# Kernel tuning notes

Hardware: AMD Instinct MI355X
Metric: run time of the kernel (lower is better)

The kernel has to match this reference:

```python
"""One inference step (1 layer) of a hybrid decoder: parallel gated token mixers
(causal chunked spatial-gating MLP + short gated convolution), cross-attention into
256 memory tokens, squared-ReLU MLP, pre-RMSNorm, final RMSNorm.

Inputs:
  x_prompt    (BATCH, SEQ, D_MODEL)          new sequences, positions 0..SEQ-1
  x_sample    (DEC_BATCH, DEC_SEQ, D_MODEL)  new tokens at positions PAST_LEN..PAST_LEN+DEC_SEQ-1
  state_conv  (DEPTH, DEC_BATCH, CONV_W-1, B_WIDTH)          last 2 pre-conv rows (C * xin)
  cache_mem_k (DEPTH, DEC_BATCH, N_MEM, X_HEADS, X_HEAD_DIM) memory keys
  cache_mem_v (DEPTH, DEC_BATCH, N_MEM, X_HEADS, X_HEAD_DIM) memory values
  mem_prompt  (BATCH, N_MEM, D_MODEL)        memory tokens of the prompt group
  followed by the learned weights (leading DEPTH axis).

Returns the tuple
  (y_prompt      (BATCH, SEQ, D_MODEL),
   y_sample      (DEC_BATCH, DEC_SEQ, D_MODEL),
   mem_k_prompt  (DEPTH, BATCH, N_MEM, X_HEADS, X_HEAD_DIM),
   mem_v_prompt  (DEPTH, BATCH, N_MEM, X_HEADS, X_HEAD_DIM),
   conv_prompt   (DEPTH, BATCH, CONV_W-1, B_WIDTH),
   conv_sample   (DEPTH, DEC_BATCH, CONV_W-1, B_WIDTH),
   chunk_v_sample(DEPTH, DEC_BATCH, DEC_SEQ, A_WIDTH))
"""
import jax, jax.numpy as jnp
from jax import lax
import numpy as np

D_MODEL = 2048
BATCH = 4
SEQ = 2048
DEPTH = 1
DEC_BATCH = 128
DEC_SEQ = 8

CHUNK = 128
A_WIDTH = 1024
A_GROUPS = 4
A_GROUP_DIM = A_WIDTH // A_GROUPS
B_WIDTH = 1024
CONV_W = 3
N_MEM = 256
X_HEADS = 4
X_HEAD_DIM = D_MODEL // X_HEADS
D_FF = 4 * D_MODEL
EPS = 1e-6
IN_WIDTHS = (A_WIDTH, A_WIDTH, B_WIDTH, B_WIDTH, B_WIDTH, D_MODEL, D_MODEL)
IN_WIDTH = sum(IN_WIDTHS)
IN_SPLITS = tuple(int(s) for s in np.cumsum(IN_WIDTHS)[:-1])


def rmsnorm(x, g):
    xf = x.astype(jnp.float32)
    r = lax.rsqrt(jnp.mean(xf * xf, axis=-1, keepdims=True) + EPS)
    return (xf * r).astype(x.dtype) * g


def layernorm(x, g, b):
    xf = x.astype(jnp.float32)
    mu = jnp.mean(xf, axis=-1, keepdims=True)
    var = jnp.mean(jnp.square(xf - mu), axis=-1, keepdims=True)
    return ((xf - mu) * lax.rsqrt(var + EPS)).astype(x.dtype) * g + b


def chunk_spatial_gate(u, v, w_s, b_s):
    """u * (tril(W_s) v + b) within chunks of CHUNK positions.
    u, v: (N, T, A_WIDTH); T is a multiple of CHUNK, or T < CHUNK (first rows of a new chunk).
    w_s: (A_GROUPS, CHUNK, CHUNK); b_s: (A_GROUPS, CHUNK)."""
    n, t, _ = v.shape
    L = CHUNK if t % CHUNK == 0 else t
    nc = t // L
    mask = jnp.tril(jnp.ones((L, L), dtype=bool))
    ws = jnp.where(mask, w_s[:, :L, :L], 0).astype(v.dtype)
    vc = v.reshape(n, nc, L, A_GROUPS, A_GROUP_DIM)
    z = jnp.einsum("gts,bcsgd->bctgd", ws, vc) + b_s[:, :L].T[None, None, :, :, None]
    return u * z.reshape(n, t, A_WIDTH)


def causal_dwconv(p, prev, w):
    """Depthwise causal conv of width CONV_W. p: (N, T, W); prev: (N, CONV_W-1, W); w: (CONV_W, W)."""
    t = p.shape[1]
    xp = jnp.concatenate([prev, p], axis=1)
    y = sum(w[k] * xp[:, k:k + t] for k in range(CONV_W))
    return y, xp[:, t:]


def mem_kv(mem, g_mem, w_k, w_v):
    n = mem.shape[0]
    mn = rmsnorm(mem, g_mem)
    k = (mn @ w_k).reshape(n, N_MEM, X_HEADS, X_HEAD_DIM)
    v = (mn @ w_v).reshape(n, N_MEM, X_HEADS, X_HEAD_DIM)
    return k, v


def cross_attn(hn, k, v, w_q, w_xo):
    n, t, _ = hn.shape
    q = (hn @ w_q).reshape(n, t, X_HEADS, X_HEAD_DIM)
    s = jnp.einsum("bthd,bmhd->bhtm", q, k).astype(jnp.float32) * (X_HEAD_DIM ** -0.5)
    p = jax.nn.softmax(s, axis=-1).astype(v.dtype)
    o = jnp.einsum("bhtm,bmhd->bthd", p, v).reshape(n, t, D_MODEL)
    return o @ w_xo


def layer(x, conv_prev, k_mem, v_mem, norm_mix_g, w_in, ln_v_g, ln_v_b, w_spatial, b_spatial,
          conv_w, w_branch_a, w_branch_b, w_mix_out, norm_x_g, w_q, w_x_out, norm_mlp_g, w_up, w_down):
    xn = rmsnorm(x, norm_mix_g)
    u, v, bg, cg, xin, ga, gb = jnp.split(xn @ w_in, IN_SPLITS, axis=-1)
    v = layernorm(v, ln_v_g, ln_v_b)
    y_a = chunk_spatial_gate(u, v, w_spatial, b_spatial)
    conv, conv_state = causal_dwconv(cg * xin, conv_prev, conv_w)
    y_b = bg * conv
    merged = jax.nn.sigmoid(ga) * (y_a @ w_branch_a) + jax.nn.sigmoid(gb) * (y_b @ w_branch_b)
    h = x + merged @ w_mix_out
    h = h + cross_attn(rmsnorm(h, norm_x_g), k_mem, v_mem, w_q, w_x_out)
    h = h + jnp.square(jax.nn.relu(rmsnorm(h, norm_mlp_g) @ w_up)) @ w_down
    return h, v, conv_state


def setup_inputs(seed: int = 0) -> dict:
    key = jax.random.key(seed)
    ks = jax.random.split(key, 32)
    f32 = jnp.float32

    def nrm(k, shape, scale=1.0):
        return jax.random.normal(k, shape, f32) * scale

    def gain(k, shape):
        return 1.0 + 0.1 * jax.random.normal(k, shape, f32)

    return {
        "x_prompt": nrm(ks[0], (BATCH, SEQ, D_MODEL)),
        "x_sample": nrm(ks[1], (DEC_BATCH, DEC_SEQ, D_MODEL)),
        "state_conv": nrm(ks[2], (DEPTH, DEC_BATCH, CONV_W - 1, B_WIDTH)),
        "cache_mem_k": nrm(ks[3], (DEPTH, DEC_BATCH, N_MEM, X_HEADS, X_HEAD_DIM)),
        "cache_mem_v": nrm(ks[4], (DEPTH, DEC_BATCH, N_MEM, X_HEADS, X_HEAD_DIM)),
        "mem_prompt": nrm(ks[5], (BATCH, N_MEM, D_MODEL)),
        "norm_mix_g": gain(ks[6], (DEPTH, D_MODEL)),
        "w_in": nrm(ks[7], (DEPTH, D_MODEL, IN_WIDTH), D_MODEL ** -0.5),
        "ln_v_g": gain(ks[8], (DEPTH, A_WIDTH)),
        "ln_v_b": nrm(ks[9], (DEPTH, A_WIDTH), 0.02),
        "w_spatial": nrm(ks[10], (DEPTH, A_GROUPS, CHUNK, CHUNK), CHUNK ** -0.5),
        "b_spatial": gain(ks[11], (DEPTH, A_GROUPS, CHUNK)),
        "conv_w": nrm(ks[12], (DEPTH, CONV_W, B_WIDTH), CONV_W ** -0.5),
        "w_branch_a": nrm(ks[13], (DEPTH, A_WIDTH, D_MODEL), A_WIDTH ** -0.5),
        "w_branch_b": nrm(ks[14], (DEPTH, B_WIDTH, D_MODEL), B_WIDTH ** -0.5),
        "w_mix_out": nrm(ks[15], (DEPTH, D_MODEL, D_MODEL), D_MODEL ** -0.5),
        "norm_x_g": gain(ks[16], (DEPTH, D_MODEL)),
        "norm_mem_g": gain(ks[17], (DEPTH, D_MODEL)),
        "w_q": nrm(ks[18], (DEPTH, D_MODEL, D_MODEL), D_MODEL ** -0.5),
        "w_k": nrm(ks[19], (DEPTH, D_MODEL, D_MODEL), D_MODEL ** -0.5),
        "w_v": nrm(ks[20], (DEPTH, D_MODEL, D_MODEL), D_MODEL ** -0.5),
        "w_x_out": nrm(ks[21], (DEPTH, D_MODEL, D_MODEL), D_MODEL ** -0.5),
        "norm_mlp_g": gain(ks[22], (DEPTH, D_MODEL)),
        "w_up": nrm(ks[23], (DEPTH, D_MODEL, D_FF), D_MODEL ** -0.5),
        "w_down": nrm(ks[24], (DEPTH, D_FF, D_MODEL), D_FF ** -0.5),
        "norm_final_g": gain(ks[25], (D_MODEL,)),
    }


def reference(x_prompt, x_sample, state_conv, cache_mem_k, cache_mem_v, mem_prompt,
              norm_mix_g, w_in, ln_v_g, ln_v_b, w_spatial, b_spatial, conv_w,
              w_branch_a, w_branch_b, w_mix_out, norm_x_g, norm_mem_g, w_q, w_k, w_v,
              w_x_out, norm_mlp_g, w_up, w_down, norm_final_g):
    hp, hs = x_prompt, x_sample
    mem_k_list, mem_v_list, conv_p_list, conv_s_list, chunk_v_list = [], [], [], [], []
    for l in range(DEPTH):
        lp = (norm_mix_g[l], w_in[l], ln_v_g[l], ln_v_b[l], w_spatial[l], b_spatial[l], conv_w[l],
              w_branch_a[l], w_branch_b[l], w_mix_out[l], norm_x_g[l], w_q[l], w_x_out[l],
              norm_mlp_g[l], w_up[l], w_down[l])
        k_p, v_p = mem_kv(mem_prompt, norm_mem_g[l], w_k[l], w_v[l])
        zero_prev = jnp.zeros((hp.shape[0], CONV_W - 1, B_WIDTH), hp.dtype)
        hp, _, conv_p = layer(hp, zero_prev, k_p, v_p, *lp)
        hs, v_s, conv_s = layer(hs, state_conv[l], cache_mem_k[l], cache_mem_v[l], *lp)
        mem_k_list.append(k_p)
        mem_v_list.append(v_p)
        conv_p_list.append(conv_p)
        conv_s_list.append(conv_s)
        chunk_v_list.append(v_s)
    y_prompt = rmsnorm(hp, norm_final_g)
    y_sample = rmsnorm(hs, norm_final_g)
    mem_k_prompt = jnp.stack(mem_k_list, axis=0)
    mem_v_prompt = jnp.stack(mem_v_list, axis=0)
    conv_prompt = jnp.stack(conv_p_list, axis=0)
    conv_sample = jnp.stack(conv_s_list, axis=0)
    chunk_v_sample = jnp.stack(chunk_v_list, axis=0)
    return (y_prompt, y_sample, mem_k_prompt, mem_v_prompt, conv_prompt, conv_sample, chunk_v_sample)
```

## Files before the change

### kernel.hip

```cpp
#include <hip/hip_runtime.h>
#include <hip/hip_cooperative_groups.h>
#include <cstdio>
#include <cstdint>
namespace cg = cooperative_groups;

#define LAS __attribute__((address_space(3)))
typedef unsigned short bf16_t;
typedef short bf16x8 __attribute__((ext_vector_type(8)));
typedef float f32x4 __attribute__((ext_vector_type(4)));
typedef float f32x2 __attribute__((ext_vector_type(2)));
typedef unsigned u32x4 __attribute__((ext_vector_type(4)));
typedef unsigned u32x2 __attribute__((ext_vector_type(2)));

constexpr int DM = 2048, MP = 8192, MS = 1024, MT = MP + MS  ;
constexpr int NIN = 9216, FF = 8192, NMEM = 256, XH = 4, XD = 512;
constexpr int C_U = 0, C_V = 1024, C_BG = 2048, C_CG = 3072, C_XIN = 4096, C_GA = 5120, C_GB = 7168;
constexpr float EPS = 1e-6f, QSCALE = 0.04419417382415922f  ;
constexpr size_t O_Y = 0, O_MK = 18874368, O_MV = 20971520, O_CP = 23068672, O_CS = 23076864, O_CV = 23339008;
constexpr size_t MiB = 1u << 20;
constexpr size_t WS_CTL = 0, CTL_BYTES = 1 * MiB;
constexpr size_t WS_WIN = 2 * MiB;
constexpr size_t WS_WA = 54 * MiB, WS_WB = 58 * MiB;
constexpr size_t WS_WMIX = 62 * MiB, WS_WQ = 70 * MiB, WS_WXO = 78 * MiB;
constexpr size_t WS_WUP = 86 * MiB;
// ... 92 lines not shown
    const char* cA = cur.A; const char* cB = cur.B;
    PG8_STAGE(PG8_SB(0, 0), cB, voffB); PG8_STAGE(PG8_SB(0, 1), cB + hstepB, voffB); PG8_STAGE(PG8_SA(0, 0), cA, voffA); PG8_STAGE(PG8_SA(0, 1), cA + hstepA, voffA);
    if (wr == 1) PG8_BAR;
    PG8_WAIT_V(2); PG8_BAR;
    PG8_STAGE(PG8_SB(1, 0), cB + kstep, voffB); PG8_STAGE(PG8_SA(1, 0), cA + kstep, voffA); PG8_STAGE(PG8_SB(1, 1), cB + hstepB + kstep, voffB);
    PG8_WAIT_V(6); PG8_BAR;
    for (;;) {
        const bool has_next = S.next(ui + 1, nxt);
        int nt = cur.nkt; asm volatile("" : "+s"(nt));
        const char* nA = has_next ? nxt.A : cA; const char* nB = has_next ? nxt.B : cB;
        for (int t = 0; t < nt; t += 2) {
            const bool last = (t == nt - 2);
            const char* a1 = cA + (size_t)(t + 1) * kstep;
            const char* a2 = last ? nA : cA + (size_t)(t + 2) * kstep; const char* b2 = last ? nB : cB + (size_t)(t + 2) * kstep;
            const char* a3 = a2 + kstep; const char* b3 = b2 + kstep;
            PG8_LDB(B0, 0, 0); PG8_LDB(B1, 0, 1); PG8_SCHED; PG8_LDA(At, 0, 0); PG8_STAGE(PG8_SA(1, 1), a1 + hstepA, voffA);
            PG8_WAIT_V(8); PG8_WAIT_L(0); PG8_BAR; PG8_MMA(0, 0, At, B0); PG8_MMA(0, 1, At, B1); PG8_BAR; PG8_SCHED;
            PG8_LDA(At, 0, 1); PG8_STAGE(PG8_SB(0, 0), b2, voffB); PG8_STAGE(PG8_SB(0, 1), b2 + hstepB, voffB); PG8_STAGE(PG8_SA(0, 0), a2, voffA);
            PG8_WAIT_V(8); PG8_WAIT_L(0); PG8_BAR; PG8_MMA(1, 0, At, B0); PG8_MMA(1, 1, At, B1); PG8_BAR; PG8_SCHED;
            PG8_LDB(B0, 1, 0); PG8_LDB(B1, 1, 1); PG8_SCHED; PG8_LDA(At, 1, 0); PG8_STAGE(PG8_SA(0, 1), a2 + hstepA, voffA);
            PG8_WAIT_V(8); PG8_WAIT_L(0); PG8_BAR; PG8_MMA(0, 0, At, B0); PG8_MMA(0, 1, At, B1); PG8_BAR; PG8_SCHED;
            PG8_LDA(At, 1, 1); PG8_STAGE(PG8_SB(1, 0), b3, voffB); PG8_STAGE(PG8_SB(1, 1), b3 + hstepB, voffB); PG8_STAGE(PG8_SA(1, 0), a3, voffA);
            PG8_WAIT_V(8); PG8_WAIT_L(0); PG8_BAR; PG8_MMA(1, 0, At, B0); PG8_MMA(1, 1, At, B1); PG8_BAR; PG8_SCHED;
        }
        if constexpr (ALIGN_EPI) { if (wr == 0) PG8_BAR; }
        if constexpr (!Epi::AFTER_DRAIN) { E(acc, cur, wr, wc, fr, fq); }
        if (!has_next) break;
#pragma unroll
        for (int a = 0; a < 2; ++a)
#pragma unroll
// ... 72 lines not shown
    __device__ __forceinline__ bool next(int i, Unit& u) const {
        if (!tail) { const int L = i * G + c; if (L >= 288) return false; int pm, pn; rect_order(L, 36, 8, pm, pn);
            u.A = A + (size_t)pm * atile; u.B = B + (size_t)pn * btile; u.orow = pm * BM; u.ocol = pn * BM; u.aux = 0; u.nkt = NT; return true; }
        const int vcu = (c & 7) * 32 + (c >> 3);
        if (i == 0) { const int pm = vcu >> 3, pn = vcu & 7; u.A = A + (size_t)pm * atile; u.B = B + (size_t)pn * btile; u.orow = pm * BM; u.ocol = pn * BM; u.aux = 0; u.nkt = NT; return true; }
        if (i == 1) { const int t = vcu >> 3, s = vcu & 7, pm = 32 + (t >> 3), pn = t & 7, nk = NT >> 3;
            u.A = A + (size_t)pm * atile + (size_t)(s * nk) * (BK * 2); u.B = B + (size_t)pn * btile + (size_t)(s * nk) * (BK * 2);
            u.orow = (t >> 3) * BM; u.ocol = pn * BM; u.aux = 1 + s; u.nkt = nk; return true; }
        return false;
    }
};
#define EPI_ROWS_BEGIN _Pragma("unroll") for (int ai = 0; ai < 2; ++ai) _Pragma("unroll") for (int m = 0; m < 4; ++m) { const int rl = ai * HALF + wr * 64 + m * 16 + fr;
#define EPI_ROWS_END }

struct EpiIn {
    static constexpr bool PERM = true, AFTER_DRAIN = false;
    bf16_t* P1; float* memk; float* memv; bf16_t* KP; bf16_t* VPT;
    __device__ __forceinline__ void operator()(const f32x4 (&acc)[2][2][4][2], const Unit& u, int wr, int wc, int fr, int fq) const {
        const int cl0 = wc * 32 + 8 * fq;
        if (u.aux == 0) {
            EPI_ROWS_BEGIN
                bf16_t* rowp = P1 + (size_t)(u.orow + rl) * NIN + u.ocol + cl0;
#pragma unroll
                for (int bj = 0; bj < 2; ++bj) { const f32x4 v0 = acc[ai][bj][m][0], v1 = acc[ai][bj][m][1];
                    u32x4 w; w.x = cvt_pk_bf16(v0[0], v0[1]); w.y = cvt_pk_bf16(v0[2], v0[3]); w.z = cvt_pk_bf16(v1[0], v1[1]); w.w = cvt_pk_bf16(v1[2], v1[3]);
                    *(u32x4*)(rowp + bj * HALF) = w; }
            EPI_ROWS_END
        } else {
            const bool isV = u.ocol >= DM; const int cb = u.ocol - (isV ? DM : 0) + cl0;
            float* fo = isV ? memv : memk;
            EPI_ROWS_BEGIN
                const int row = u.orow + rl;
#pragma unroll
                for (int bj = 0; bj < 2; ++bj) { const f32x4 v0 = acc[ai][bj][m][0], v1 = acc[ai][bj][m][1]; const int col = cb + bj * HALF;
                    *(f32x4*)(fo + (size_t)row * DM + col) = v0; *(f32x4*)(fo + (size_t)row * DM + col + 4) = v1;
                    u32x4 w; w.x = cvt_pk_bf16(v0[0], v0[1]); w.y = cvt_pk_bf16(v0[2], v0[3]); w.z = cvt_pk_bf16(v1[0], v1[1]); w.w = cvt_pk_bf16(v1[2], v1[3]);
                    if (!isV) { *(u32x4*)(KP + (size_t)row * DM + col) = w; }
                    else { bf16_t* vp = VPT + ((size_t)(row >> 8) * DM + col) * 256 + (row & 255);
                        vp[0 * 256] = (bf16_t)(w.x & 0xffff); vp[1 * 256] = (bf16_t)(w.x >> 16); vp[2 * 256] = (bf16_t)(w.y & 0xffff); vp[3 * 256] = (bf16_t)(w.y >> 16);
                        vp[4 * 256] = (bf16_t)(w.z & 0xffff); vp[5 * 256] = (bf16_t)(w.z >> 16); vp[6 * 256] = (bf16_t)(w.w & 0xffff); vp[7 * 256] = (bf16_t)(w.w >> 16); } }
            EPI_ROWS_END
        }
    }
};
struct EpiSp {
    static constexpr bool PERM = true, AFTER_DRAIN = false;
    const bf16_t* P1; const float* bsp; bf16_t* YA;
    __device__ __forceinline__ void operator()(const f32x4 (&acc)[2][2][4][2], const Unit& u, int wr, int wc, int fr, int fq) const {
        const int g = u.ocol >> 8, cl0 = wc * 32 + 8 * fq;
#pragma unroll
        for (int ai = 0; ai < 2; ++ai) if (ai == u.aux) {
#pragma unroll
            for (int m = 0; m < 4; ++m) { const int t = wr * 64 + m * 16 + fr; const int row = u.orow + t; const float bs = bsp[g * 128 + t];
#pragma unroll
                for (int bj = 0; bj < 2; ++bj) { const int col = u.ocol + bj * HALF + cl0;
                    const u32x4 uw = *(const u32x4*)(P1 + (size_t)row * NIN + C_U + col); float uf[8]; unpack8(uw, uf);
                    const f32x4 v0 = acc[ai][bj][m][0], v1 = acc[ai][bj][m][1];
                    u32x4 w; w.x = cvt_pk_bf16(uf[0] * (v0[0] + bs), uf[1] * (v0[1] + bs)); w.y = cvt_pk_bf16(uf[2] * (v0[2] + bs), uf[3] * (v0[3] + bs));
                    w.z = cvt_pk_bf16(uf[4] * (v1[0] + bs), uf[5] * (v1[1] + bs)); w.w = cvt_pk_bf16(uf[6] * (v1[2] + bs), uf[7] * (v1[3] + bs));
                    *(u32x4*)(YA + (size_t)row * 1024 + col) = w; } }
        }
    }
};
struct EpiGA {
    static constexpr bool PERM = false, AFTER_DRAIN = false;
    const bf16_t* P1; float* TMP;
    __device__ __forceinline__ void operator()(const f32x4 (&acc)[2][2][4][2], const Unit& u, int wr, int wc, int fr, int fq) const {
        EPI_ROWS_BEGIN
            const int row = u.orow + rl;
#pragma unroll
            for (int bj = 0; bj < 2; ++bj)
#pragma unroll
                for (int n = 0; n < 2; ++n) { const int col = u.ocol + bj * HALF + wc * 32 + 16 * n + 4 * fq;
                    const u32x2 gw = *(const u32x2*)(P1 + (size_t)row * NIN + C_GA + col); const f32x4 v = acc[ai][bj][m][n];
                    f32x4 o; o[0] = sigmoidf_(bf_lo(gw.x)) * v[0]; o[1] = sigmoidf_(bf_hi(gw.x)) * v[1]; o[2] = sigmoidf_(bf_lo(gw.y)) * v[2]; o[3] = sigmoidf_(bf_hi(gw.y)) * v[3];
                    *(f32x4*)(TMP + (size_t)row * DM + col) = o; }
        EPI_ROWS_END
    }
};
struct EpiGB {
    static constexpr bool PERM = true, AFTER_DRAIN = false;
    const bf16_t* P1; const float* TMP; bf16_t* MRG;
    __device__ __forceinline__ void operator()(const f32x4 (&acc)[2][2][4][2], const Unit& u, int wr, int wc, int fr, int fq) const {
        const int cl0 = wc * 32 + 8 * fq;
        EPI_ROWS_BEGIN
            const int row = u.orow + rl;
#pragma unroll
            for (int bj = 0; bj < 2; ++bj) { const int col = u.ocol + bj * HALF + cl0;
                const u32x4 gw = *(const u32x4*)(P1 + (size_t)row * NIN + C_GB + col); float gf[8]; unpack8(gw, gf);
                const f32x4 t0 = *(const f32x4*)(TMP + (size_t)row * DM + col), t1 = *(const f32x4*)(TMP + (size_t)row * DM + col + 4);
                const f32x4 v0 = acc[ai][bj][m][0], v1 = acc[ai][bj][m][1];
                u32x4 w; w.x = cvt_pk_bf16(t0[0] + sigmoidf_(gf[0]) * v0[0], t0[1] + sigmoidf_(gf[1]) * v0[1]); w.y = cvt_pk_bf16(t0[2] + sigmoidf_(gf[2]) * v0[2], t0[3] + sigmoidf_(gf[3]) * v0[3]);
                w.z = cvt_pk_bf16(t1[0] + sigmoidf_(gf[4]) * v1[0], t1[1] + sigmoidf_(gf[5]) * v1[1]); w.w = cvt_pk_bf16(t1[2] + sigmoidf_(gf[6]) * v1[2], t1[3] + sigmoidf_(gf[7]) * v1[3]);
                *(u32x4*)(MRG + (size_t)row * DM + col) = w; }
        EPI_ROWS_END
    }
};
struct EpiRes {
    static constexpr bool PERM = false, AFTER_DRAIN = false;
    const float* resA; const float* resB; int split; float* out;
    __device__ __forceinline__ void operator()(const f32x4 (&acc)[2][2][4][2], const Unit& u, int wr, int wc, int fr, int fq) const {
        const float* rbase = (u.orow < split) ? resA + (size_t)u.orow * DM : resB + (size_t)(u.orow - split) * DM;
        float* obase = out + (size_t)u.orow * DM;
        EPI_ROWS_BEGIN
#pragma unroll
            for (int bj = 0; bj < 2; ++bj)
#pragma unroll
                for (int n = 0; n < 2; ++n) { const size_t off = (size_t)rl * DM + u.ocol + bj * HALF + wc * 32 + 16 * n + 4 * fq;
                    const f32x4 r = *(const f32x4*)(rbase + off); *(f32x4*)(obase + off) = r + acc[ai][bj][m][n]; }
        EPI_ROWS_END
    }
};
template <int MODE  > struct EpiBf {
    static constexpr bool PERM = true, AFTER_DRAIN = false;
    bf16_t* O; int ldc; float scale;
    __device__ __forceinline__ void operator()(const f32x4 (&acc)[2][2][4][2], const Unit& u, int wr, int wc, int fr, int fq) const {
        const int cl0 = wc * 32 + 8 * fq;
        EPI_ROWS_BEGIN
            bf16_t* rowp = O + (size_t)(u.orow + rl) * ldc + u.ocol + cl0;
#pragma unroll
            for (int bj = 0; bj < 2; ++bj) { f32x4 v0 = acc[ai][bj][m][0], v1 = acc[ai][bj][m][1];
                if (MODE == 0) { v0 = v0 * scale; v1 = v1 * scale; }
                else {
#pragma unroll
                    for (int e = 0; e < 4; ++e) { const float a = fmaxf(v0[e], 0.f), b = fmaxf(v1[e], 0.f); v0[e] = a * a; v1[e] = b * b; } }
                u32x4 w; w.x = cvt_pk_bf16(v0[0], v0[1]); w.y = cvt_pk_bf16(v0[2], v0[3]); w.z = cvt_pk_bf16(v1[0], v1[1]); w.w = cvt_pk_bf16(v1[2], v1[3]);
                *(u32x4*)(rowp + bj * HALF) = w; }
        EPI_ROWS_END
    }
};
struct EpiSoftmax {
    static constexpr bool PERM = true, AFTER_DRAIN = true;
    bf16_t* PS;
    __device__ __forceinline__ void fused(f32x4 (&acc)[2][2][4][2], const Unit& u, int wr, int wc, int fr, int fq, LAS unsigned char* lds, int wid, int lane) const {
        LAS f32x2* X = (LAS f32x2*)lds;
        float mxl[2][4];
        EPI_ROWS_BEGIN
            float mx = -3.0e38f;
#pragma unroll
            for (int bj = 0; bj < 2; ++bj)
#pragma unroll
                for (int n = 0; n < 2; ++n) { const f32x4 v = acc[ai][bj][m][n]; mx = fmaxf(mx, fmaxf(fmaxf(v[0], v[1]), fmaxf(v[2], v[3]))); }
            mx = fmaxf(mx, __shfl_xor(mx, 16)); mx = fmaxf(mx, __shfl_xor(mx, 32));
            float s = 0.f;
#pragma unroll
            for (int bj = 0; bj < 2; ++bj)
#pragma unroll
// ... 11 lines not shown
            const f32x2 a = X[rl * 4 + 0], b = X[rl * 4 + 1], c = X[rl * 4 + 2], d = X[rl * 4 + 3];
            const float M = fmaxf(fmaxf(a.x, b.x), fmaxf(c.x, d.x));
            const float L = a.y * __expf(a.x - M) + b.y * __expf(b.x - M) + c.y * __expf(c.x - M) + d.y * __expf(d.x - M);
            const float f = __expf(mxl[ai][m] - M) / L;
            bf16_t* rowp = PS + (size_t)(u.orow + rl) * 256 + cl0;
#pragma unroll
            for (int bj = 0; bj < 2; ++bj) { const f32x4 v0 = acc[ai][bj][m][0] * f, v1 = acc[ai][bj][m][1] * f;
                u32x4 w; w.x = cvt_pk_bf16(v0[0], v0[1]); w.y = cvt_pk_bf16(v0[2], v0[3]); w.z = cvt_pk_bf16(v1[0], v1[1]); w.w = cvt_pk_bf16(v1[2], v1[3]);
                *(u32x4*)(rowp + bj * HALF) = w; }
        EPI_ROWS_END
        LDS_WAIT(); __builtin_amdgcn_s_barrier(); asm volatile("" ::: "memory");
    }
};

template <class Base> struct EpiTail {
    static constexpr bool PERM = Base::PERM, AFTER_DRAIN = false;
    Base base; float* part;
    __device__ __forceinline__ void operator()(const f32x4 (&acc)[2][2][4][2], const Unit& u, int wr, int wc, int fr, int fq) const {
        if (u.aux == 0) { base(acc, u, wr, wc, fr, fq); return; }
        float* pb = part + (size_t)(u.aux - 1) * (MS * DM) + (size_t)u.orow * DM + u.ocol;
        EPI_ROWS_BEGIN
#pragma unroll
            for (int bj = 0; bj < 2; ++bj)
#pragma unroll
                for (int n = 0; n < 2; ++n) { const int col = PERM ? (bj * HALF + wc * 32 + 8 * fq + 4 * n) : (bj * HALF + wc * 32 + 16 * n + 4 * fq);
                    *(f32x4*)(pb + (size_t)rl * DM + col) = acc[ai][bj][m][n]; }
        EPI_ROWS_END
    }
};
}

// ... 63 lines not shown

struct Frame {
    LAS unsigned char* lds;
    int tid, lane, wave, G, bx;
    float* out; unsigned char* ws;
};
typedef const float* cfp_t;
__device__ __forceinline__ const float* karg_in(int i) {
    asm volatile("" : "+s"(i));
    const __attribute__((address_space(4))) cfp_t* ka = (const __attribute__((address_space(4))) cfp_t*)__builtin_amdgcn_kernarg_segment_ptr();
    return ka[i];
}
#define IN(i) karg_in(i)
#define WSP(T, off) ((T*)(F.ws + (off)))

__device__ __forceinline__ void p0_transpose_item(const float* W, int K, int N, bf16_t* WT, int row_off, LAS float* scr, int item, int lane) {
    const int nblk = N / 32, kb = item / nblk, nb = item % nblk, k0 = 64 * kb, n0 = 32 * nb;
#pragma unroll 8
    for (int i = 0; i < 32; ++i) { const int kk = 2 * i + (lane >> 5); scr[kk * 33 + (lane & 31)] = W[(size_t)(k0 + kk) * N + n0 + (lane & 31)]; }
    LDS_WAIT(); asm volatile("" ::: "memory");
    const int c = lane & 7;
#pragma unroll
    for (int j = 0; j < 4; ++j) { const int n = (lane >> 3) + 8 * j; const LAS float* s = scr + (8 * c) * 33 + n;
        u32x4 o; o.x = cvt_pk_bf16(s[0 * 33], s[1 * 33]); o.y = cvt_pk_bf16(s[2 * 33], s[3 * 33]); o.z = cvt_pk_bf16(s[4 * 33], s[5 * 33]); o.w = cvt_pk_bf16(s[6 * 33], s[7 * 33]);
        *(u32x4*)(WT + (size_t)(row_off + n0 + n) * K + k0 + 8 * c) = o; }
    LDS_WAIT(); asm volatile("" ::: "memory");
}
template <bool OUT_F32> __device__ __forceinline__ void rms_row(const float* xrow, const float* g, void* orow, int lane) {
    const f32x4* xr = (const f32x4*)xrow + lane; f32x4 v[8]; float ss = 0.f;
#pragma unroll
    for (int j = 0; j < 8; ++j) { v[j] = xr[64 * j]; ss += (v[j].x * v[j].x + v[j].y * v[j].y) + (v[j].z * v[j].z + v[j].w * v[j].w); }
    const float r = rsqrtf(wave_sum(ss) * (1.f / DM) + EPS);
    const f32x4* gr = (const f32x4*)g + lane;
#pragma unroll
    for (int j = 0; j < 8; ++j) { const f32x4 gg = gr[64 * j]; const f32x4 o = v[j] * r * gg;
        if (OUT_F32) ((f32x4*)orow)[lane + 64 * j] = o;
        else { u32x2 w; w.x = cvt_pk_bf16(o.x, o.y); w.y = cvt_pk_bf16(o.z, o.w); ((u32x2*)orow)[lane + 64 * j] = w; } }
}

__device__ __forceinline__ void phase_prologue(Frame& F) {
    LAS float* scr = (LAS float*)(F.lds + F.wave * 16384);
    const int gw = F.bx * NWAVES + F.wave, NGW = F.G * NWAVES;
    constexpr int I_IN = 32 * 288, I_SQ = 32 * 64, I_BR = 16 * 64, I_UP = 32 * 256, I_DN = 128 * 64;
    constexpr int NITEMS = I_IN + 5 * I_SQ + 2 * I_BR + I_UP + I_DN;
    bf16_t* WIN = WSP(bf16_t, WS_WIN);
    for (int it = gw; it < NITEMS; it += NGW) {
        int r = it;
        if (r < I_IN) { p0_transpose_item(IN(7), DM, NIN, WIN, 0, scr, r, F.lane); continue; } r -= I_IN;
        if (r < I_SQ) { p0_transpose_item(IN(19), DM, DM, WIN, NIN, scr, r, F.lane); continue; } r -= I_SQ;
        if (r < I_SQ) { p0_transpose_item(IN(20), DM, DM, WIN, NIN + DM, scr, r, F.lane); continue; } r -= I_SQ;
        if (r < I_SQ) { p0_transpose_item(IN(15), DM, DM, WSP(bf16_t, WS_WMIX), 0, scr, r, F.lane); continue; } r -= I_SQ;
        if (r < I_SQ) { p0_transpose_item(IN(18), DM, DM, WSP(bf16_t, WS_WQ), 0, scr, r, F.lane); continue; } r -= I_SQ;
        if (r < I_SQ) { p0_transpose_item(IN(21), DM, DM, WSP(bf16_t, WS_WXO), 0, scr, r, F.lane); continue; } r -= I_SQ;
        if (r < I_BR) { p0_transpose_item(IN(13), 1024, DM, WSP(bf16_t, WS_WA), 0, scr, r, F.lane); continue; } r -= I_BR;
        if (r < I_BR) { p0_transpose_item(IN(14), 1024, DM, WSP(bf16_t, WS_WB), 0, scr, r, F.lane); continue; } r -= I_BR;
        if (r < I_UP) { p0_transpose_item(IN(23), DM, FF, WSP(bf16_t, WS_WUP), 0, scr, r, F.lane); continue; } r -= I_UP;
        p0_transpose_item(IN(24), FF, DM, WSP(bf16_t, WS_WDN), 0, scr, r, F.lane);
    }
    bf16_t* XN = WSP(bf16_t, WS_XN);
    for (int m = gw; m < MT + 1024; m += NGW) {
        const float* src = m < MP ? IN(0) + (size_t)m * DM : (m < MT ? IN(1) + (size_t)(m - MP) * DM : IN(5) + (size_t)(m - MT) * DM);
        rms_row<false>(src, m < MT ? IN(6) : IN(17), XN + (size_t)m * DM, F.lane);
    }
    bf16_t* WS = WSP(bf16_t, WS_WSP);
    for (int i = F.bx * 512 + F.tid; i < 4 * 128 * 128; i += F.G * 512) { const int t = (i >> 7) & 127, s = i & 127; const float w = (s <= t) ? IN(10)[i] : 0.f; WS[i] = (bf16_t)(cvt_pk_bf16(w, 0.f) & 0xffff); }
}

__device__ __forceinline__ void phase_mixprep(Frame& F) {
    const bf16_t* P1 = WSP(bf16_t, WS_P1);
    {
        bf16_t* YB = WSP(bf16_t, WS_YB); const float* cw = IN(12); const float* st = IN(2);
        for (int it = F.bx * 512 + F.tid; it < MT * 128; it += F.G * 512) {
            const int row = it >> 7, c0 = (it & 127) * 8;
            const bf16_t* pr = P1 + (size_t)row * NIN;
            float cg[8], xi[8], p0[8], p1[8], p2[8], bg[8];
            unpack8(*(const u32x4*)(pr + C_CG + c0), cg); unpack8(*(const u32x4*)(pr + C_XIN + c0), xi); unpack8(*(const u32x4*)(pr + C_BG + c0), bg);
#pragma unroll
            for (int e = 0; e < 8; ++e) p0[e] = cg[e] * xi[e];
            int pos, b; const bool prompt = row < MP;
            if (prompt) { pos = row & 2047; b = row >> 11; } else { pos = (row - MP) & 7; b = (row - MP) >> 3; }
            if (pos >= 1) { unpack8(*(const u32x4*)(pr - NIN + C_CG + c0), cg); unpack8(*(const u32x4*)(pr - NIN + C_XIN + c0), xi);
#pragma unroll
                for (int e = 0; e < 8; ++e) p1[e] = cg[e] * xi[e]; }
            else if (prompt) {
#pragma unroll
                for (int e = 0; e < 8; ++e) p1[e] = 0.f; }
            else { const f32x4 a = *(const f32x4*)(st + ((size_t)b * 2 + 1) * 1024 + c0), c = *(const f32x4*)(st + ((size_t)b * 2 + 1) * 1024 + c0 + 4);
                p1[0] = a.x; p1[1] = a.y; p1[2] = a.z; p1[3] = a.w; p1[4] = c.x; p1[5] = c.y; p1[6] = c.z; p1[7] = c.w; }
            if (pos >= 2) { unpack8(*(const u32x4*)(pr - 2 * NIN + C_CG + c0), cg); unpack8(*(const u32x4*)(pr - 2 * NIN + C_XIN + c0), xi);
#pragma unroll
                for (int e = 0; e < 8; ++e) p2[e] = cg[e] * xi[e]; }
            else if (prompt) {
#pragma unroll
                for (int e = 0; e < 8; ++e) p2[e] = 0.f; }
            else { const int sr = (pos == 1) ? 1 : 0; const f32x4 a = *(const f32x4*)(st + ((size_t)b * 2 + sr) * 1024 + c0), c = *(const f32x4*)(st + ((size_t)b * 2 + sr) * 1024 + c0 + 4);
                p2[0] = a.x; p2[1] = a.y; p2[2] = a.z; p2[3] = a.w; p2[4] = c.x; p2[5] = c.y; p2[6] = c.z; p2[7] = c.w; }
            float y[8];
#pragma unroll
            for (int e = 0; e < 8; ++e) y[e] = bg[e] * (cw[c0 + e] * p2[e] + cw[1024 + c0 + e] * p1[e] + cw[2048 + c0 + e] * p0[e]);
            u32x4 w; w.x = cvt_pk_bf16(y[0], y[1]); w.y = cvt_pk_bf16(y[2], y[3]); w.z = cvt_pk_bf16(y[4], y[5]); w.w = cvt_pk_bf16(y[6], y[7]);
            *(u32x4*)(YB + (size_t)row * 1024 + c0) = w;
            const int tail = prompt ? 2046 : 6;
            if (pos >= tail) { float* o = F.out + (prompt ? O_CP : O_CS) + ((size_t)b * 2 + (pos - tail)) * 1024 + c0;
                *(f32x4*)o = (f32x4){p0[0], p0[1], p0[2], p0[3]}; *(f32x4*)(o + 4) = (f32x4){p0[4], p0[5], p0[6], p0[7]}; }
        }
    }
    {
        const float* lg = IN(8); const float* lb = IN(9); const float* wsp = IN(10); const float* bsp = IN(11);
        bf16_t* YA = WSP(bf16_t, WS_YA);
        const int gw = F.bx * NWAVES + F.wave, NGW = F.G * NWAVES;
        for (int sq = gw; sq < 128; sq += NGW) {
            const int row0 = MP + sq * 8;
            float mu[8], rs[8];
#pragma unroll
            for (int t = 0; t < 8; ++t) {
                const bf16_t* pr = P1 + (size_t)(row0 + t) * NIN + C_V + 8 * F.lane;
// ... 22 lines not shown
                    for (int e = 0; e < 8; ++e) vl[t][e] = (a[e] - mu[t]) * rs[t] * gg[e] + bb[e];
                    float* o = F.out + O_CV + (size_t)(sq * 8 + t) * 1024 + c0;
                    *(f32x4*)o = (f32x4){vl[t][0], vl[t][1], vl[t][2], vl[t][3]}; *(f32x4*)(o + 4) = (f32x4){vl[t][4], vl[t][5], vl[t][6], vl[t][7]};
                }
#pragma unroll
                for (int t = 0; t < 8; ++t) {
                    float z[8]; const float bs = bsp[g * 128 + t];
#pragma unroll
                    for (int e = 0; e < 8; ++e) z[e] = bs;
#pragma unroll
                    for (int s = 0; s < 8; ++s) if (s <= t) { const float w = wsp[(size_t)g * 16384 + t * 128 + s];
#pragma unroll
                        for (int e = 0; e < 8; ++e) z[e] += w * vl[s][e]; }
                    float uf[8]; unpack8(*(const u32x4*)(P1 + (size_t)(row0 + t) * NIN + C_U + c0), uf);
                    u32x4 w; w.x = cvt_pk_bf16(uf[0] * z[0], uf[1] * z[1]); w.y = cvt_pk_bf16(uf[2] * z[2], uf[3] * z[3]); w.z = cvt_pk_bf16(uf[4] * z[4], uf[5] * z[5]); w.w = cvt_pk_bf16(uf[6] * z[6], uf[7] * z[7]);
                    *(u32x4*)(YA + (size_t)(row0 + t) * 1024 + c0) = w;
                }
            }
        }
    }
    {
        const float* lg = IN(8); const float* lb = IN(9);
        bf16_t* VT = WSP(bf16_t, WS_VT);
        LAS bf16_t* T = (LAS bf16_t*)F.lds;
        for (int un = F.bx; un < 256; un += F.G) {
            const int chunk = un >> 2, g = un & 3;
            const bool mine = ((F.lane >> 5) == (g & 1));
            const int cm = 256 * g + 8 * (F.lane & 31);
            float gg[8], bb[8];
            { const f32x4 a = *(const f32x4*)(lg + cm), b = *(const f32x4*)(lg + cm + 4), c = *(const f32x4*)(lb + cm), d = *(const f32x4*)(lb + cm + 4);
              gg[0] = a.x; gg[1] = a.y; gg[2] = a.z; gg[3] = a.w; gg[4] = b.x; gg[5] = b.y; gg[6] = b.z; gg[7] = b.w;
// ... 147 lines not shown
#define SEAM() do { xcd_barrier(xbar); int t_ = threadIdx.x; asm volatile("" : "+v"(t_)); F.tid = t_; F.lane = t_ & 63; } while (0)
#ifndef PHASE_MASK
#define PHASE_MASK 0xffffffffu
#endif
#define PH(k) ((PHASE_MASK >> (k)) & 1u)
    using namespace pg8;
    const char* XN = (const char*)(F.ws + WS_XN);
    const bool tail = (F.G == 256);

    if (PH(0)) phase_prologue(F);
    SEAM0();
    if (PH(1)) {
        SchedIn S{XN, (const char*)(F.ws + WS_WIN), F.G, F.bx};
        EpiIn E{WSP(bf16_t, WS_P1), F.out + O_MK, F.out + O_MV, WSP(bf16_t, WS_KP), WSP(bf16_t, WS_VPT)};
        gemm_phase<EpiIn, SchedIn, true>(F.lds, DM, DM, S, E);
    }
    SEAM();
    if (PH(2)) phase_mixprep(F);
    SEAM();
    if (PH(3)) {
        SchedSp S{(const char*)(F.ws + WS_WSP), (const char*)(F.ws + WS_VT), F.G, F.bx};
        EpiSp E{WSP(bf16_t, WS_P1), IN(11), WSP(bf16_t, WS_YA)};
        gemm_phase<EpiSp, SchedSp, true>(F.lds, 128, 128, S, E);
    }
    SEAM();
    if (PH(4)) {
        SchedRect S{(const char*)(F.ws + WS_YA), (const char*)(F.ws + WS_WA), (size_t)BM * 1024 * 2, (size_t)BM * 1024 * 2, 36, 8, F.G, F.bx, 16};
        EpiGA E{WSP(bf16_t, WS_P1), WSP(float, WS_TMP)};
        gemm_phase<EpiGA, SchedRect, true>(F.lds, 1024, 1024, S, E);
    }
    SEAM();
    if (PH(5)) {
        SchedRect S{(const char*)(F.ws + WS_YB), (const char*)(F.ws + WS_WB), (size_t)BM * 1024 * 2, (size_t)BM * 1024 * 2, 36, 8, F.G, F.bx, 16};
        EpiGB E{WSP(bf16_t, WS_P1), WSP(float, WS_TMP), WSP(bf16_t, WS_MRG)};
        gemm_phase<EpiGB, SchedRect, true>(F.lds, 1024, 1024, S, E);
    }
    SEAM();
    if (PH(6)) {
        SchedTail S{(const char*)(F.ws + WS_MRG), (const char*)(F.ws + WS_WMIX), (size_t)BM * DM * 2, (size_t)BM * DM * 2, 32, F.G, F.bx, tail};
        EpiTail<EpiRes> E{{IN(0), IN(1), MP, WSP(float, WS_H1)}, WSP(float, WS_PART)};
        gemm_phase<EpiTail<EpiRes>, SchedTail, true>(F.lds, DM, DM, S, E);
    }
    SEAM();
    phase_rms<false>(F, WSP(float, WS_H1), IN(16), WSP(bf16_t, WS_XN), tail ? WSP(float, WS_PART) : nullptr, IN(1), WSP(float, WS_H1) + (size_t)MP * DM);
    SEAM();
    if (PH(7)) {
        SchedTail S{XN, (const char*)(F.ws + WS_WQ), (size_t)BM * DM * 2, (size_t)BM * DM * 2, 32, F.G, F.bx, tail};
        EpiTail<EpiBf<0>> E{{WSP(bf16_t, WS_Q), DM, QSCALE}, WSP(float, WS_PART)};
        gemm_phase<EpiTail<EpiBf<0>>, SchedTail, true>(F.lds, DM, DM, S, E);
    }
// ... 12 lines not shown
        gemm_phase<EpiBf<0>, SchedO, true>(F.lds, 256, 256, S, E);
    }
    SEAM();
    if (PH(10)) {
        SchedTail S{(const char*)(F.ws + WS_O), (const char*)(F.ws + WS_WXO), (size_t)BM * DM * 2, (size_t)BM * DM * 2, 32, F.G, F.bx, tail};
        EpiTail<EpiRes> E{{WSP(float, WS_H1), WSP(float, WS_H1), 1 << 30, WSP(float, WS_H2)}, WSP(float, WS_PART)};
        gemm_phase<EpiTail<EpiRes>, SchedTail, true>(F.lds, DM, DM, S, E);
    }
    SEAM();
    phase_rms<false>(F, WSP(float, WS_H2), IN(22), WSP(bf16_t, WS_XN), tail ? WSP(float, WS_PART) : nullptr, WSP(float, WS_H1) + (size_t)MP * DM, WSP(float, WS_H2) + (size_t)MP * DM);
    SEAM();
    if (PH(11)) {
        SchedRect S{XN, (const char*)(F.ws + WS_WUP), (size_t)BM * DM * 2, (size_t)BM * DM * 2, 36, 32, F.G, F.bx, 32};
        EpiBf<1> E{WSP(bf16_t, WS_UP), FF, 1.0f};
        gemm_phase<EpiBf<1>, SchedRect, true>(F.lds, DM, DM, S, E);
    }
    SEAM();
    if (PH(12)) {
        SchedTail S{(const char*)(F.ws + WS_UP), (const char*)(F.ws + WS_WDN), (size_t)BM * FF * 2, (size_t)BM * FF * 2, 128, F.G, F.bx, tail};
        EpiTail<EpiRes> E{{WSP(float, WS_H2), WSP(float, WS_H2), 1 << 30, WSP(float, WS_H2)}, WSP(float, WS_PART)};
        gemm_phase<EpiTail<EpiRes>, SchedTail, true>(F.lds, FF, FF, S, E);
    }
    SEAM();
    phase_rms<true>(F, WSP(float, WS_H2), IN(25), F.out + O_Y, tail ? WSP(float, WS_PART) : nullptr, WSP(float, WS_H2) + (size_t)MP * DM, nullptr);
}

extern "C" void kernel_launch(void* const* d_in, const int* in_sizes, int n_in, void* d_out, int out_size, void* d_ws, size_t ws_size, hipStream_t stream) {
    static int grid = 0;
    if (grid == 0) {
        if (n_in != 26 || ws_size < WS_END) { fprintf(stderr, "kernel_launch: unexpected n_in %d / ws_size %zu\n", n_in, ws_size); grid = -1; return; }
// ... 19 lines not shown
```

Baseline: 1.759 ms.

## Merge branch-A/B gate GEMMs into one K=2048 GEMM and spread weight conversion

The two 1024-deep branch GEMMs (A then B, with an fp32 TMP round trip) become one GEMM over K=2048 on concatenated [YA|YB] inputs against stacked weights. The input-projection epilogue precomputes the gate sigmoids. A mid-K hook rescales the partial accumulator by sigmoid(ga)/sigmoid(gb), and the final epilogue multiplies by sigmoid(gb). Weight transpose/convert work that is not needed early is moved out of the prologue into idle CU slots after the tail of later GEMM phases. This removes one grid-wide phase, the fp32 TMP traffic and prologue latency, at the cost of a division by a clamped sigmoid that can lose precision when the gate saturates.

```diff
diff --git a/kernel.hip b/kernel.hip
--- a/kernel.hip
+++ b/kernel.hip
@@ -130,6 +130,7 @@
             const char* a1 = cA + (size_t)(t + 1) * kstep;
             const char* a2 = last ? nA : cA + (size_t)(t + 2) * kstep; const char* b2 = last ? nB : cB + (size_t)(t + 2) * kstep;
             const char* a3 = a2 + kstep; const char* b3 = b2 + kstep;
+            if constexpr (Epi::MIDK) { if (t == (nt >> 1)) E.mid(acc, cur, wr, wc, fr, fq); }
             PG8_LDB(B0, 0, 0); PG8_LDB(B1, 0, 1); PG8_SCHED; PG8_LDA(At, 0, 0); PG8_STAGE(PG8_SA(1, 1), a1 + hstepA, voffA);
             PG8_WAIT_V(8); PG8_WAIT_L(0); PG8_BAR; PG8_MMA(0, 0, At, B0); PG8_MMA(0, 1, At, B1); PG8_BAR; PG8_SCHED;
             PG8_LDA(At, 0, 1); PG8_STAGE(PG8_SB(0, 0), b2, voffB); PG8_STAGE(PG8_SB(0, 1), b2 + hstepB, voffB); PG8_STAGE(PG8_SA(0, 0), a2, voffA);
@@ -232,15 +233,22 @@
 #define EPI_ROWS_END }
 
 struct EpiIn {
-    static constexpr bool PERM = true, AFTER_DRAIN = false;
+    static constexpr bool PERM = true, AFTER_DRAIN = false, MIDK = false;
     bf16_t* P1; float* memk; float* memv; bf16_t* KP; bf16_t* VPT;
     __device__ __forceinline__ void operator()(const f32x4 (&acc)[2][2][4][2], const Unit& u, int wr, int wc, int fr, int fq) const {
         const int cl0 = wc * 32 + 8 * fq;
         if (u.aux == 0) {
+            const bool gate = u.ocol >= C_GA;
             EPI_ROWS_BEGIN
                 bf16_t* rowp = P1 + (size_t)(u.orow + rl) * NIN + u.ocol + cl0;
 #pragma unroll
-                for (int bj = 0; bj < 2; ++bj) { const f32x4 v0 = acc[ai][bj][m][0], v1 = acc[ai][bj][m][1];
+                for (int bj = 0; bj < 2; ++bj) { f32x4 v0 = acc[ai][bj][m][0], v1 = acc[ai][bj][m][1];
+                    if (gate) {
+                        const f32x4 g0 = acc[ai][1][m][0], g1 = acc[ai][1][m][1];
+#pragma unroll
+                        for (int e = 0; e < 4; ++e) { const float sb0 = sigmoidf_(g0[e]), sb1 = sigmoidf_(g1[e]);
+                            if (bj == 0) { v0[e] = sigmoidf_(v0[e]) * __builtin_amdgcn_rcpf(fmaxf(sb0, 1e-30f)); v1[e] = sigmoidf_(v1[e]) * __builtin_amdgcn_rcpf(fmaxf(sb1, 1e-30f)); }
+                            else { v0[e] = fmaxf(sb0, 1e-30f); v1[e] = fmaxf(sb1, 1e-30f); } } }
                     u32x4 w; w.x = cvt_pk_bf16(v0[0], v0[1]); w.y = cvt_pk_bf16(v0[2], v0[3]); w.z = cvt_pk_bf16(v1[0], v1[1]); w.w = cvt_pk_bf16(v1[2], v1[3]);
                     *(u32x4*)(rowp + bj * HALF) = w; }
             EPI_ROWS_END
@@ -262,7 +270,7 @@
     }
 };
 struct EpiSp {
-    static constexpr bool PERM = true, AFTER_DRAIN = false;
+    static constexpr bool PERM = true, AFTER_DRAIN = false, MIDK = false;
     const bf16_t* P1; const float* bsp; bf16_t* YA;
     __device__ __forceinline__ void operator()(const f32x4 (&acc)[2][2][4][2], const Unit& u, int wr, int wc, int fr, int fq) const {
         const int g = u.ocol >> 8, cl0 = wc * 32 + 8 * fq;
@@ -276,46 +284,48 @@
                     const f32x4 v0 = acc[ai][bj][m][0], v1 = acc[ai][bj][m][1];
                     u32x4 w; w.x = cvt_pk_bf16(uf[0] * (v0[0] + bs), uf[1] * (v0[1] + bs)); w.y = cvt_pk_bf16(uf[2] * (v0[2] + bs), uf[3] * (v0[3] + bs));
                     w.z = cvt_pk_bf16(uf[4] * (v1[0] + bs), uf[5] * (v1[1] + bs)); w.w = cvt_pk_bf16(uf[6] * (v1[2] + bs), uf[7] * (v1[3] + bs));
-                    *(u32x4*)(YA + (size_t)row * 1024 + col) = w; } }
+                    *(u32x4*)(YA + (size_t)row * DM + col) = w; } }
         }
     }
 };
-struct EpiGA {
-    static constexpr bool PERM = false, AFTER_DRAIN = false;
-    const bf16_t* P1; float* TMP;
+struct EpiMerged {
+    static constexpr bool PERM = true, AFTER_DRAIN = false, MIDK = true;
+    const bf16_t* P1; bf16_t* MRG;
+    __device__ __forceinline__ void mid(f32x4 (&acc)[2][2][4][2], const Unit& u, int wr, int wc, int fr, int fq) const {
+        asm volatile("" : "+v"(fr), "+v"(fq));
+        const bf16_t* pb = P1 + (size_t)(u.orow + wr * 64 + fr) * NIN + C_GA + (u.ocol >> 7) * 256 + wc * 32 + 8 * fq;
+#pragma unroll
+        for (int ai = 0; ai < 2; ++ai) {
+            u32x4 r[4][2];
+#pragma unroll
+            for (int m = 0; m < 4; ++m)
+#pragma unroll
+                for (int bj = 0; bj < 2; ++bj) r[m][bj] = *(const u32x4*)(pb + (size_t)(ai * HALF + m * 16) * NIN + bj * 256);
+#pragma unroll
+            for (int m = 0; m < 4; ++m)
+#pragma unroll
+                for (int bj = 0; bj < 2; ++bj) { float f[8]; unpack8(r[m][bj], f);
+#pragma unroll
+                    for (int e = 0; e < 4; ++e) { acc[ai][bj][m][0][e] *= f[e]; acc[ai][bj][m][1][e] *= f[4 + e]; } }
+            asm volatile("" ::: "memory");
+        }
+    }
     __device__ __forceinline__ void operator()(const f32x4 (&acc)[2][2][4][2], const Unit& u, int wr, int wc, int fr, int fq) const {
+        const int cl0 = wc * 32 + 8 * fq;
+        const bf16_t* pb = P1 + (size_t)(u.orow + wr * 64 + fr) * NIN + C_GA + (u.ocol >> 7) * 256 + 128 + cl0;
         EPI_ROWS_BEGIN
             const int row = u.orow + rl;
 #pragma unroll
-            for (int bj = 0; bj < 2; ++bj)
-#pragma unroll
-                for (int n = 0; n < 2; ++n) { const int col = u.ocol + bj * HALF + wc * 32 + 16 * n + 4 * fq;
-                    const u32x2 gw = *(const u32x2*)(P1 + (size_t)row * NIN + C_GA + col); const f32x4 v = acc[ai][bj][m][n];
-                    f32x4 o; o[0] = sigmoidf_(bf_lo(gw.x)) * v[0]; o[1] = sigmoidf_(bf_hi(gw.x)) * v[1]; o[2] = sigmoidf_(bf_lo(gw.y)) * v[2]; o[3] = sigmoidf_(bf_hi(gw.y)) * v[3];
-                    *(f32x4*)(TMP + (size_t)row * DM + col) = o; }
-        EPI_ROWS_END
-    }
-};
-struct EpiGB {
-    static constexpr bool PERM = true, AFTER_DRAIN = false;
-    const bf16_t* P1; const float* TMP; bf16_t* MRG;
-    __device__ __forceinline__ void operator()(const f32x4 (&acc)[2][2][4][2], const Unit& u, int wr, int wc, int fr, int fq) const {
-        const int cl0 = wc * 32 + 8 * fq;
-        EPI_ROWS_BEGIN
-            const int row = u.orow + rl;
-#pragma unroll
             for (int bj = 0; bj < 2; ++bj) { const int col = u.ocol + bj * HALF + cl0;
-                const u32x4 gw = *(const u32x4*)(P1 + (size_t)row * NIN + C_GB + col); float gf[8]; unpack8(gw, gf);
-                const f32x4 t0 = *(const f32x4*)(TMP + (size_t)row * DM + col), t1 = *(const f32x4*)(TMP + (size_t)row * DM + col + 4);
+                float sb[8]; unpack8(*(const u32x4*)(pb + (size_t)(ai * HALF + m * 16) * NIN + bj * 256), sb);
                 const f32x4 v0 = acc[ai][bj][m][0], v1 = acc[ai][bj][m][1];
-                u32x4 w; w.x = cvt_pk_bf16(t0[0] + sigmoidf_(gf[0]) * v0[0], t0[1] + sigmoidf_(gf[1]) * v0[1]); w.y = cvt_pk_bf16(t0[2] + sigmoidf_(gf[2]) * v0[2], t0[3] + sigmoidf_(gf[3]) * v0[3]);
-                w.z = cvt_pk_bf16(t1[0] + sigmoidf_(gf[4]) * v1[0], t1[1] + sigmoidf_(gf[5]) * v1[1]); w.w = cvt_pk_bf16(t1[2] + sigmoidf_(gf[6]) * v1[2], t1[3] + sigmoidf_(gf[7]) * v1[3]);
+                u32x4 w; w.x = cvt_pk_bf16(v0[0] * sb[0], v0[1] * sb[1]); w.y = cvt_pk_bf16(v0[2] * sb[2], v0[3] * sb[3]); w.z = cvt_pk_bf16(v1[0] * sb[4], v1[1] * sb[5]); w.w = cvt_pk_bf16(v1[2] * sb[6], v1[3] * sb[7]);
                 *(u32x4*)(MRG + (size_t)row * DM + col) = w; }
         EPI_ROWS_END
     }
 };
 struct EpiRes {
-    static constexpr bool PERM = false, AFTER_DRAIN = false;
+    static constexpr bool PERM = false, AFTER_DRAIN = false, MIDK = false;
     const float* resA; const float* resB; int split; float* out;
     __device__ __forceinline__ void operator()(const f32x4 (&acc)[2][2][4][2], const Unit& u, int wr, int wc, int fr, int fq) const {
         const float* rbase = (u.orow < split) ? resA + (size_t)u.orow * DM : resB + (size_t)(u.orow - split) * DM;
@@ -330,7 +340,7 @@
     }
 };
 template <int MODE  > struct EpiBf {
-    static constexpr bool PERM = true, AFTER_DRAIN = false;
+    static constexpr bool PERM = true, AFTER_DRAIN = false, MIDK = false;
     bf16_t* O; int ldc; float scale;
     __device__ __forceinline__ void operator()(const f32x4 (&acc)[2][2][4][2], const Unit& u, int wr, int wc, int fr, int fq) const {
         const int cl0 = wc * 32 + 8 * fq;
@@ -348,7 +358,7 @@
     }
 };
 struct EpiSoftmax {
-    static constexpr bool PERM = true, AFTER_DRAIN = true;
+    static constexpr bool PERM = true, AFTER_DRAIN = true, MIDK = false;
     bf16_t* PS;
     __device__ __forceinline__ void fused(f32x4 (&acc)[2][2][4][2], const Unit& u, int wr, int wc, int fr, int fq, LAS unsigned char* lds, int wid, int lane) const {
         LAS f32x2* X = (LAS f32x2*)lds;
@@ -390,7 +400,7 @@
 };
 
 template <class Base> struct EpiTail {
-    static constexpr bool PERM = Base::PERM, AFTER_DRAIN = false;
+    static constexpr bool PERM = Base::PERM, AFTER_DRAIN = false, MIDK = false;
     Base base; float* part;
     __device__ __forceinline__ void operator()(const f32x4 (&acc)[2][2][4][2], const Unit& u, int wr, int wc, int fr, int fq) const {
         if (u.aux == 0) { base(acc, u, wr, wc, fr, fq); return; }
@@ -484,7 +494,7 @@
 #define IN(i) karg_in(i)
 #define WSP(T, off) ((T*)(F.ws + (off)))
 
-__device__ __forceinline__ void p0_transpose_item(const float* W, int K, int N, bf16_t* WT, int row_off, LAS float* scr, int item, int lane) {
+__device__ __forceinline__ void p0_transpose_item(const float* W, int K, int N, bf16_t* WT, int row_off, LAS float* scr, int item, int lane, int ldk, int koff) {
     const int nblk = N / 32, kb = item / nblk, nb = item % nblk, k0 = 64 * kb, n0 = 32 * nb;
 #pragma unroll 8
     for (int i = 0; i < 32; ++i) { const int kk = 2 * i + (lane >> 5); scr[kk * 33 + (lane & 31)] = W[(size_t)(k0 + kk) * N + n0 + (lane & 31)]; }
@@ -493,7 +503,7 @@
 #pragma unroll
     for (int j = 0; j < 4; ++j) { const int n = (lane >> 3) + 8 * j; const LAS float* s = scr + (8 * c) * 33 + n;
         u32x4 o; o.x = cvt_pk_bf16(s[0 * 33], s[1 * 33]); o.y = cvt_pk_bf16(s[2 * 33], s[3 * 33]); o.z = cvt_pk_bf16(s[4 * 33], s[5 * 33]); o.w = cvt_pk_bf16(s[6 * 33], s[7 * 33]);
-        *(u32x4*)(WT + (size_t)(row_off + n0 + n) * K + k0 + 8 * c) = o; }
+        *(u32x4*)(WT + (size_t)(row_off + n0 + n) * ldk + koff + k0 + 8 * c) = o; }
     LDS_WAIT(); asm volatile("" ::: "memory");
 }
 template <bool OUT_F32> __device__ __forceinline__ void rms_row(const float* xrow, const float* g, void* orow, int lane) {
@@ -508,25 +518,39 @@
         else { u32x2 w; w.x = cvt_pk_bf16(o.x, o.y); w.y = cvt_pk_bf16(o.z, o.w); ((u32x2*)orow)[lane + 64 * j] = w; } }
 }
 
+constexpr int I_IN = 32 * 288, I_SQ = 32 * 64, I_BR = 16 * 64, I_UP = 32 * 256, I_DN = 128 * 64;
+constexpr int CV_A0 = 0, CV_A1 = I_IN + 2 * I_SQ;
+constexpr int CV_B1 = CV_A1 + 3 * I_SQ + 2 * I_BR;
+constexpr int CV_C1 = CV_B1 + I_UP;
+constexpr int CV_D1 = CV_C1 + I_DN;
+__device__ __forceinline__ void convert_one(Frame& F, int it, LAS float* scr) {
+    int r = it, K = DM, N = DM, ro = 0, ldk = DM, koff = 0, src_i; size_t wso;
+    if (r < I_IN) { src_i = 7; N = NIN; wso = WS_WIN; const int n0 = 32 * (r % 288);
+        if (n0 >= C_GB) { const int j = n0 - C_GB; ro = C_GA + (j >> 7) * 256 + 128 + (j & 127) - n0; }
+        else if (n0 >= C_GA) { const int j = n0 - C_GA; ro = C_GA + (j >> 7) * 256 + (j & 127) - n0; } }
+    else if ((r -= I_IN) < I_SQ) { src_i = 19; wso = WS_WIN; ro = NIN; }
+    else if ((r -= I_SQ) < I_SQ) { src_i = 20; wso = WS_WIN; ro = NIN + DM; }
+    else if ((r -= I_SQ) < I_SQ) { src_i = 15; wso = WS_WMIX; }
+    else if ((r -= I_SQ) < I_SQ) { src_i = 18; wso = WS_WQ; }
+    else if ((r -= I_SQ) < I_SQ) { src_i = 21; wso = WS_WXO; }
+    else if ((r -= I_SQ) < I_BR) { src_i = 13; wso = WS_WA; K = 1024; }
+    else if ((r -= I_BR) < I_BR) { src_i = 14; wso = WS_WA; K = 1024; koff = 1024; }
+    else if ((r -= I_BR) < I_UP) { src_i = 23; wso = WS_WUP; N = FF; }
+    else { r -= I_UP; src_i = 24; wso = WS_WDN; K = FF; ldk = FF; }
+    p0_transpose_item(IN(src_i), K, N, (bf16_t*)(F.ws + wso), ro, scr, r, F.lane, ldk, koff);
+}
+__device__ __forceinline__ void convert_fill(Frame& F, int i0, int i1, int n_units) {
+    const int rounds = (n_units + F.G - 1) / F.G, nfull = n_units - (rounds - 1) * F.G;
+    int slot = F.bx - nfull, nslots = F.G - nfull;
+    if (nslots == 0) { slot = F.bx; nslots = F.G; }
+    if (slot < 0) return;
+    LAS float* scr = (LAS float*)(F.lds + F.wave * 16384);
+    for (int it = i0 + slot * NWAVES + F.wave; it < i1; it += nslots * NWAVES) convert_one(F, it, scr);
+}
 __device__ __forceinline__ void phase_prologue(Frame& F) {
     LAS float* scr = (LAS float*)(F.lds + F.wave * 16384);
     const int gw = F.bx * NWAVES + F.wave, NGW = F.G * NWAVES;
-    constexpr int I_IN = 32 * 288, I_SQ = 32 * 64, I_BR = 16 * 64, I_UP = 32 * 256, I_DN = 128 * 64;
-    constexpr int NITEMS = I_IN + 5 * I_SQ + 2 * I_BR + I_UP + I_DN;
-    bf16_t* WIN = WSP(bf16_t, WS_WIN);
-    for (int it = gw; it < NITEMS; it += NGW) {
-        int r = it;
-        if (r < I_IN) { p0_transpose_item(IN(7), DM, NIN, WIN, 0, scr, r, F.lane); continue; } r -= I_IN;
-        if (r < I_SQ) { p0_transpose_item(IN(19), DM, DM, WIN, NIN, scr, r, F.lane); continue; } r -= I_SQ;
-        if (r < I_SQ) { p0_transpose_item(IN(20), DM, DM, WIN, NIN + DM, scr, r, F.lane); continue; } r -= I_SQ;
-        if (r < I_SQ) { p0_transpose_item(IN(15), DM, DM, WSP(bf16_t, WS_WMIX), 0, scr, r, F.lane); continue; } r -= I_SQ;
-        if (r < I_SQ) { p0_transpose_item(IN(18), DM, DM, WSP(bf16_t, WS_WQ), 0, scr, r, F.lane); continue; } r -= I_SQ;
-        if (r < I_SQ) { p0_transpose_item(IN(21), DM, DM, WSP(bf16_t, WS_WXO), 0, scr, r, F.lane); continue; } r -= I_SQ;
-        if (r < I_BR) { p0_transpose_item(IN(13), 1024, DM, WSP(bf16_t, WS_WA), 0, scr, r, F.lane); continue; } r -= I_BR;
-        if (r < I_BR) { p0_transpose_item(IN(14), 1024, DM, WSP(bf16_t, WS_WB), 0, scr, r, F.lane); continue; } r -= I_BR;
-        if (r < I_UP) { p0_transpose_item(IN(23), DM, FF, WSP(bf16_t, WS_WUP), 0, scr, r, F.lane); continue; } r -= I_UP;
-        p0_transpose_item(IN(24), FF, DM, WSP(bf16_t, WS_WDN), 0, scr, r, F.lane);
-    }
+    for (int it = CV_A0 + gw; it < CV_A1; it += NGW) convert_one(F, it, scr);
     bf16_t* XN = WSP(bf16_t, WS_XN);
     for (int m = gw; m < MT + 1024; m += NGW) {
         const float* src = m < MP ? IN(0) + (size_t)m * DM : (m < MT ? IN(1) + (size_t)(m - MP) * DM : IN(5) + (size_t)(m - MT) * DM);
@@ -539,7 +563,7 @@
 __device__ __forceinline__ void phase_mixprep(Frame& F) {
     const bf16_t* P1 = WSP(bf16_t, WS_P1);
     {
-        bf16_t* YB = WSP(bf16_t, WS_YB); const float* cw = IN(12); const float* st = IN(2);
+        bf16_t* YB = WSP(bf16_t, WS_YA);   const float* cw = IN(12); const float* st = IN(2);
         for (int it = F.bx * 512 + F.tid; it < MT * 128; it += F.G * 512) {
             const int row = it >> 7, c0 = (it & 127) * 8;
             const bf16_t* pr = P1 + (size_t)row * NIN;
@@ -569,7 +593,7 @@
 #pragma unroll
             for (int e = 0; e < 8; ++e) y[e] = bg[e] * (cw[c0 + e] * p2[e] + cw[1024 + c0 + e] * p1[e] + cw[2048 + c0 + e] * p0[e]);
             u32x4 w; w.x = cvt_pk_bf16(y[0], y[1]); w.y = cvt_pk_bf16(y[2], y[3]); w.z = cvt_pk_bf16(y[4], y[5]); w.w = cvt_pk_bf16(y[6], y[7]);
-            *(u32x4*)(YB + (size_t)row * 1024 + c0) = w;
+            *(u32x4*)(YB + (size_t)row * DM + 1024 + c0) = w;
             const int tail = prompt ? 2046 : 6;
             if (pos >= tail) { float* o = F.out + (prompt ? O_CP : O_CS) + ((size_t)b * 2 + (pos - tail)) * 1024 + c0;
                 *(f32x4*)o = (f32x4){p0[0], p0[1], p0[2], p0[3]}; *(f32x4*)(o + 4) = (f32x4){p0[4], p0[5], p0[6], p0[7]}; }
@@ -622,7 +646,7 @@
                         for (int e = 0; e < 8; ++e) z[e] += w * vl[s][e]; }
                     float uf[8]; unpack8(*(const u32x4*)(P1 + (size_t)(row0 + t) * NIN + C_U + c0), uf);
                     u32x4 w; w.x = cvt_pk_bf16(uf[0] * z[0], uf[1] * z[1]); w.y = cvt_pk_bf16(uf[2] * z[2], uf[3] * z[3]); w.z = cvt_pk_bf16(uf[4] * z[4], uf[5] * z[5]); w.w = cvt_pk_bf16(uf[6] * z[6], uf[7] * z[7]);
-                    *(u32x4*)(YA + (size_t)(row0 + t) * 1024 + c0) = w;
+                    *(u32x4*)(YA + (size_t)(row0 + t) * DM + c0) = w;
                 }
             }
         }
@@ -800,6 +824,7 @@
         SchedIn S{XN, (const char*)(F.ws + WS_WIN), F.G, F.bx};
         EpiIn E{WSP(bf16_t, WS_P1), F.out + O_MK, F.out + O_MV, WSP(bf16_t, WS_KP), WSP(bf16_t, WS_VPT)};
         gemm_phase<EpiIn, SchedIn, true>(F.lds, DM, DM, S, E);
+        convert_fill(F, CV_A1, CV_B1, 1296 + 64);
     }
     SEAM();
     if (PH(2)) phase_mixprep(F);
@@ -811,15 +836,10 @@
     }
     SEAM();
     if (PH(4)) {
-        SchedRect S{(const char*)(F.ws + WS_YA), (const char*)(F.ws + WS_WA), (size_t)BM * 1024 * 2, (size_t)BM * 1024 * 2, 36, 8, F.G, F.bx, 16};
-        EpiGA E{WSP(bf16_t, WS_P1), WSP(float, WS_TMP)};
-        gemm_phase<EpiGA, SchedRect, true>(F.lds, 1024, 1024, S, E);
-    }
-    SEAM();
-    if (PH(5)) {
-        SchedRect S{(const char*)(F.ws + WS_YB), (const char*)(F.ws + WS_WB), (size_t)BM * 1024 * 2, (size_t)BM * 1024 * 2, 36, 8, F.G, F.bx, 16};
-        EpiGB E{WSP(bf16_t, WS_P1), WSP(float, WS_TMP), WSP(bf16_t, WS_MRG)};
-        gemm_phase<EpiGB, SchedRect, true>(F.lds, 1024, 1024, S, E);
+        SchedRect S{(const char*)(F.ws + WS_YA), (const char*)(F.ws + WS_WA), (size_t)BM * DM * 2, (size_t)BM * DM * 2, 36, 8, F.G, F.bx, 32};
+        EpiMerged E{WSP(bf16_t, WS_P1), WSP(bf16_t, WS_MRG)};
+        gemm_phase<EpiMerged, SchedRect, true>(F.lds, DM, DM, S, E);
+        convert_fill(F, CV_B1, CV_C1, 288);
     }
     SEAM();
     if (PH(6)) {
@@ -862,6 +882,7 @@
         SchedRect S{XN, (const char*)(F.ws + WS_WUP), (size_t)BM * DM * 2, (size_t)BM * DM * 2, 36, 32, F.G, F.bx, 32};
         EpiBf<1> E{WSP(bf16_t, WS_UP), FF, 1.0f};
         gemm_phase<EpiBf<1>, SchedRect, true>(F.lds, DM, DM, S, E);
+        convert_fill(F, CV_C1, CV_D1, 36 * 32);
     }
     SEAM();
     if (PH(12)) {
```

After: 1.670 ms. 5.1% less time.
